# Optimization experiments

Measured on AMD Instinct MI355X. Metric: run time of the kernel, lower is better.

## Reference

```python
"""Hybrid chunk-causal streaming-encoder block (Hymba-style parallel head groups).

One trunk layer (DEPTH = 1), over all SEQ positions at once:
  mod  = SiLU(c) @ W_ada + b_ada -> adaLN (shift, scale, gate) for the mixer and the FFN sub-layer
  h    = RMSNorm(x) * (1 + scale) + shift
  P    = h @ W_in  (single combined input projection; columns partitioned as
         [conv B | conv C | conv h | MLA q-latent | MLA kv-latent | MLA rotary key])
  conv group : B * causal_depthwise_conv3(C * h_conv)           (D_MODEL/2 channels, 8 groups)
  MLA group  : multi-head latent attention, low-rank q and kv, decoupled rotary key,
               block-causal chunk mask (CHUNK = 64), swept in 128-query blocks
  x    = x + gate * W_out(concat(groupRMS(conv), groupRMS(MLA)))
  h2   = RMSNorm(x) * (1 + scale2) + shift2
  x    = x + gate2 * PEER(h2)   (product-key retrieval over 128^2 single-neuron experts)
  y    = RMSNorm(x)

Inputs: x (BATCH, SEQ, D_MODEL) f32, c (BATCH, D_MODEL) f32, per-layer weights with leading DEPTH axis.
Output: (BATCH, SEQ, D_MODEL).
"""
import jax, jax.numpy as jnp
from jax import lax
import numpy as np

D_MODEL = 2048
BATCH = 4
SEQ = 2048
DEPTH = 1

CHUNK = 64
Q_BLOCK = 128
D_CONV = D_MODEL // 2
CONV_GROUPS = 8
CONV_K = 3
QK_NOPE = 128
QK_ROPE = 64
V_HEAD = 128
MLA_HEADS = (D_MODEL // 2) // V_HEAD
D_ATTN_OUT = MLA_HEADS * V_HEAD
Q_LORA = D_MODEL // 4
KV_LORA = D_MODEL // 4
ROPE_THETA = 10000.0
D_MIX = D_CONV + D_ATTN_OUT
IN_SPLIT_SIZES = (D_CONV, D_CONV, D_CONV, Q_LORA, KV_LORA, QK_ROPE)
IN_COLS = sum(IN_SPLIT_SIZES)
PEER_HEADS = 8
PEER_N_KEYS = 128
PEER_N_EXPERTS = PEER_N_KEYS * PEER_N_KEYS
PEER_QDIM = 256
PEER_TOPK = 16
PEER_TOKEN_BLOCK = 128
N_MOD = 6
EPS = 1e-6
NEG_INF = -1e30


def rms_norm(x, g):
    x32 = x.astype(jnp.float32)
    y = x32 * lax.rsqrt(jnp.mean(x32 * x32, axis=-1, keepdims=True) + EPS)
    return (y * g.astype(jnp.float32)).astype(x.dtype)


def group_rms_norm(x, g, n_groups):
    shp = x.shape
    xg = x.reshape(shp[:-1] + (n_groups, shp[-1] // n_groups)).astype(jnp.float32)
    y = xg * lax.rsqrt(jnp.mean(xg * xg, axis=-1, keepdims=True) + EPS)
    return (y.reshape(shp) * g.astype(jnp.float32)).astype(x.dtype)


def rope_tables(seq, dim):
    inv = 1.0 / (ROPE_THETA ** (jnp.arange(0, dim, 2, dtype=jnp.float32) / dim))
    ang = jnp.arange(seq, dtype=jnp.float32)[:, None] * inv[None, :]
    return jnp.cos(ang), jnp.sin(ang)


def apply_rope(x, cos, sin):
    x32 = x.astype(jnp.float32)
    x1, x2 = jnp.split(x32, 2, axis=-1)
    out = jnp.concatenate([x1 * cos - x2 * sin, x2 * cos + x1 * sin], axis=-1)
    return out.astype(x.dtype)


def short_conv_mixer(b_gate, c_gate, h, conv_w):
    z = c_gate * h
    seq = z.shape[1]
    zp = jnp.pad(z, ((0, 0), (CONV_K - 1, 0), (0, 0)))
    y = conv_w[0] * zp[:, 0:seq]
    for k in range(1, CONV_K):
        y = y + conv_w[k] * zp[:, k:k + seq]
    return b_gate * y


def mla_attention(q_lat, kv_lat, k_rope_raw, g_q_lat, w_uq, g_kv_lat, w_ukv):
    bsz, seq, _ = q_lat.shape
    q = (rms_norm(q_lat, g_q_lat) @ w_uq).reshape(bsz, seq, MLA_HEADS, QK_NOPE + QK_ROPE)
    q_nope, q_rope = q[..., :QK_NOPE], q[..., QK_NOPE:]
    kv = (rms_norm(kv_lat, g_kv_lat) @ w_ukv).reshape(bsz, seq, MLA_HEADS, QK_NOPE + V_HEAD)
    k_nope, v = kv[..., :QK_NOPE], kv[..., QK_NOPE:]
    cos, sin = rope_tables(seq, QK_ROPE)
    q_rope = apply_rope(q_rope, cos[None, :, None, :], sin[None, :, None, :])
    k_rope = apply_rope(k_rope_raw, cos[None], sin[None])
    scale = (QK_NOPE + QK_ROPE) ** -0.5
    chunk_id = jnp.arange(seq) // CHUNK
    outs = []
    for blk in range(seq // Q_BLOCK):
        q0, q1 = blk * Q_BLOCK, (blk + 1) * Q_BLOCK
        s = (jnp.einsum('bqhd,bkhd->bhqk', q_nope[:, q0:q1], k_nope[:, :q1])
             + jnp.einsum('bqhr,bkr->bhqk', q_rope[:, q0:q1], k_rope[:, :q1])).astype(jnp.float32) * scale
        mask = chunk_id[None, :q1] <= chunk_id[q0:q1, None]
        s = jnp.where(mask, s, NEG_INF)
        p = jax.nn.softmax(s, axis=-1).astype(v.dtype)
        outs.append(jnp.einsum('bhqk,bkhd->bqhd', p, v[:, :q1]))
    o = jnp.concatenate(outs, axis=1)
    return o.reshape(bsz, seq, D_ATTN_OUT)


def peer_ffn(h, w_q, sub_keys, u_tab, v_tab):
    bsz, seq, d = h.shape
    q = (h @ w_q).reshape(bsz, seq, PEER_HEADS, 2, PEER_QDIM // 2)
    scores = jnp.einsum('bshpd,hpnd->bshpn', q, sub_keys).astype(jnp.float32)
    top_v, top_i = lax.top_k(scores, PEER_TOPK)
    cand = top_v[..., 0, :, None] + top_v[..., 1, None, :]
    cand = cand.reshape(bsz, seq, PEER_HEADS, PEER_TOPK * PEER_TOPK)
    best_v, best_i = lax.top_k(cand, PEER_TOPK)
    i1 = jnp.take_along_axis(top_i[..., 0, :], best_i // PEER_TOPK, axis=-1)
    i2 = jnp.take_along_axis(top_i[..., 1, :], best_i % PEER_TOPK, axis=-1)
    expert = i1 * PEER_N_KEYS + i2
    gate = jax.nn.softmax(best_v, axis=-1).astype(h.dtype)
    n_sel = PEER_HEADS * PEER_TOPK
    n_blk = (bsz * seq) // PEER_TOKEN_BLOCK
    hb = h.reshape(n_blk, PEER_TOKEN_BLOCK, d)
    eb = expert.reshape(n_blk, PEER_TOKEN_BLOCK, n_sel)
    gb = gate.reshape(n_blk, PEER_TOKEN_BLOCK, n_sel)

    def token_block(args):
        hx, ids, g = args
        u = u_tab[ids]
        a = jnp.einsum('td,tnd->tn', hx, u)
        act = jax.nn.gelu(a, approximate=False) * g
        return jnp.einsum('tn,tnd->td', act, v_tab[ids])

    out = lax.map(token_block, (hb, eb, gb))
    return out.reshape(bsz, seq, d)


def setup_inputs(seed: int = 0) -> dict:
    key = jax.random.key(seed)
    ks = jax.random.split(key, 20)
    f32 = jnp.float32
    nrm = lambda k, shape, s: jax.random.normal(k, shape, f32) * s
    gain = lambda k, shape: 1.0 + 0.02 * jax.random.normal(k, shape, f32)
    L = DEPTH
    return {
        'x': jax.random.normal(ks[0], (BATCH, SEQ, D_MODEL), f32),
        'c': jax.random.normal(ks[1], (BATCH, D_MODEL), f32),
        'w_ada': nrm(ks[2], (L, D_MODEL, N_MOD * D_MODEL), 0.5 * D_MODEL ** -0.5),
        'b_ada': nrm(ks[3], (L, N_MOD * D_MODEL), 0.02),
        'g_norm_mix': gain(ks[4], (L, D_MODEL)),
        'w_in': nrm(ks[5], (L, D_MODEL, IN_COLS), D_MODEL ** -0.5),
        'conv_w': nrm(ks[6], (L, CONV_K, D_CONV), CONV_K ** -0.5),
        'g_q_lat': gain(ks[7], (L, Q_LORA)),
        'w_uq': nrm(ks[8], (L, Q_LORA, MLA_HEADS * (QK_NOPE + QK_ROPE)), Q_LORA ** -0.5),
        'g_kv_lat': gain(ks[9], (L, KV_LORA)),
        'w_ukv': nrm(ks[10], (L, KV_LORA, MLA_HEADS * (QK_NOPE + V_HEAD)), KV_LORA ** -0.5),
        'g_out_conv': gain(ks[11], (L, D_CONV)),
        'g_out_attn': gain(ks[12], (L, D_ATTN_OUT)),
        'w_out': nrm(ks[13], (L, D_MIX, D_MODEL), D_MIX ** -0.5),
        'g_norm_ffn': gain(ks[14], (L, D_MODEL)),
        'peer_w_q': nrm(ks[15], (L, D_MODEL, PEER_HEADS * PEER_QDIM), D_MODEL ** -0.5),
        'peer_sub_keys': nrm(ks[16], (L, PEER_HEADS, 2, PEER_N_KEYS, PEER_QDIM // 2), (PEER_QDIM // 2) ** -0.5),
        'peer_u': nrm(ks[17], (L, PEER_N_EXPERTS, D_MODEL), D_MODEL ** -0.5),
        'peer_v': nrm(ks[18], (L, PEER_N_EXPERTS, D_MODEL), PEER_HEADS ** -0.5),
        'g_final': gain(ks[19], (D_MODEL,)),
    }


def reference(x, c, w_ada, b_ada, g_norm_mix, w_in, conv_w, g_q_lat, w_uq, g_kv_lat, w_ukv,
              g_out_conv, g_out_attn, w_out, g_norm_ffn, peer_w_q, peer_sub_keys, peer_u, peer_v, g_final):
    split_at = np.cumsum(IN_SPLIT_SIZES)[:-1].tolist()
    c_act = jax.nn.silu(c)
    for l in range(DEPTH):
        mod = c_act @ w_ada[l] + b_ada[l]
        sh_m, sc_m, gt_m, sh_f, sc_f, gt_f = [m[:, None, :] for m in jnp.split(mod, N_MOD, axis=-1)]
        h = rms_norm(x, g_norm_mix[l]) * (1 + sc_m) + sh_m
        proj = h @ w_in[l]
        b_g, c_g, h_c, q_lat, kv_lat, k_rope_raw = jnp.split(proj, split_at, axis=-1)
        conv_out = short_conv_mixer(b_g, c_g, h_c, conv_w[l])
        attn_out = mla_attention(q_lat, kv_lat, k_rope_raw, g_q_lat[l], w_uq[l],
                                 g_kv_lat[l], w_ukv[l])
        merged = jnp.concatenate([group_rms_norm(conv_out, g_out_conv[l], CONV_GROUPS),
                                  group_rms_norm(attn_out, g_out_attn[l], MLA_HEADS)], axis=-1)
        x = x + gt_m * (merged @ w_out[l])
        h2 = rms_norm(x, g_norm_ffn[l]) * (1 + sc_f) + sh_f
        x = x + gt_f * peer_ffn(h2, peer_w_q[l], peer_sub_keys[l], peer_u[l], peer_v[l])
    return rms_norm(x, g_final)
```

## Files before the change

kernel.hip:

```cpp
#include <hip/hip_runtime.h>
#include <cstdio>
#include <cstdint>

#ifndef N_LAUNCH_PER_PHASE
#define N_LAUNCH_PER_PHASE 0
#endif

#define DI __device__ __forceinline__
typedef unsigned short u16;
typedef __attribute__((ext_vector_type(8))) short bf16x8;
typedef __attribute__((ext_vector_type(16))) float f32x16;
typedef __attribute__((ext_vector_type(2))) __bf16 bf2_t;
typedef __attribute__((ext_vector_type(2))) float f2_t;
typedef __attribute__((ext_vector_type(4))) unsigned u32x4;
typedef __attribute__((ext_vector_type(2))) unsigned u32x2;
typedef __attribute__((ext_vector_type(4))) float f32x4v;
DI float4 nt_load4(const float* p) { const f32x4v t = __builtin_nontemporal_load((const f32x4v*)p); return make_float4(t[0], t[1], t[2], t[3]); }
DI void nt_store4(void* p, unsigned a, unsigned b, unsigned c, unsigned d) { const u32x4 t = {a, b, c, d}; __builtin_nontemporal_store(t, (u32x4*)p); }
#define MFMA(a, b, c) __builtin_amdgcn_mfma_f32_32x32x16_bf16((a), (b), (c), 0, 0, 0)

constexpr int T_ = 8192, D_ = 2048, S_ = 2048;
constexpr int INC = 4160;
constexpr float EPS = 1e-6f;
constexpr int NPH = 13;
// ... 33 lines not shown
static_assert((size_t)8 * T_ * 128 * 4 <= (size_t)T_ * D_ * 2, "PA alias");

constexpr int LDS_BYTES = 16 + 2 * 2 * 128 * 72 * 2 + 512;

struct Params {
  const float* in[20];
  float* out;
  char* ws;
  int ph_lo, ph_hi, coop, pad;
};

DI unsigned pk2(float a, float b) { f2_t v = {a, b}; bf2_t r = __builtin_convertvector(v, bf2_t); return __builtin_bit_cast(unsigned, r); }
DI float bflo(unsigned u) { return __uint_as_float(u << 16); }
DI float bfhi(unsigned u) { return __uint_as_float(u & 0xffff0000u); }
DI float dot2(unsigned a, unsigned b, float c) { return __builtin_amdgcn_fdot2_f32_bf16(__builtin_bit_cast(bf2_t, a), __builtin_bit_cast(bf2_t, b), c, false); }
DI float wave_sum(float v) {
#pragma unroll
  for (int o = 32; o >= 1; o >>= 1) v += __shfl_xor(v, o);
  return v;
}

#define XB_TMO      128
#define XB_XCNT(j)  (256  + 64 * (j))
#define XB_XSUB(j)  (1280 + 64 * (j))
#define XB_XGEN(j)  (2304 + 64 * (j))
#define XB_TOP      3328
#define XB_TOPGEN   3392
#define XCD_BAR_WORDS 3456
#define XB_SPIN_CAP (1u << 22)
#define LAS __attribute__((address_space(3)))
DI unsigned xb_ld(unsigned* p) { return __hip_atomic_load(p, __ATOMIC_RELAXED, __HIP_MEMORY_SCOPE_AGENT); }
DI unsigned xb_add(unsigned* p, unsigned v) { return __hip_atomic_fetch_add(p, v, __ATOMIC_RELAXED, __HIP_MEMORY_SCOPE_AGENT); }
DI unsigned xb_xcc_id() { return (unsigned)__builtin_amdgcn_s_getreg((3 << 11) | 20) & 0xFu; }
#define XB_SPIN(cond, bar) do { unsigned _sp = 0; while (cond) { __builtin_amdgcn_s_sleep(1); \
    if ((++_sp & 255u) == 0u) { if (xb_ld(&(bar)[XB_TMO])) break; if (_sp > XB_SPIN_CAP) { atomicAdd(&(bar)[XB_TMO], 1u); break; } } } } while (0)
struct XcdBarrier { unsigned* bar; unsigned x; volatile LAS unsigned* st; };
DI XcdBarrier xcd_barrier_post(unsigned* bar, volatile LAS unsigned* st) {
  XcdBarrier b; b.bar = bar; b.x = xb_xcc_id(); b.st = st;
  if (threadIdx.x == 0) (void)xb_add(&bar[XB_XCNT(b.x)], 1u);
  return b;
}
DI void xcd_barrier_complete(unsigned* bar, unsigned x, unsigned& nloc, unsigned& nx) {
  const unsigned G = gridDim.x * gridDim.y * gridDim.z;
  unsigned sum, cnt, mine, sp = 0u;
  for (;;) {
    sum = 0u; cnt = 0u; mine = 0u;
#pragma unroll
    for (unsigned j = 0; j < 16; ++j) { const unsigned c = xb_ld(&bar[XB_XCNT(j)]); sum += c; cnt += (c > 0u) ? 1u : 0u; mine = (j == x) ? c : mine; }
    if (sum == G) break;
    __builtin_amdgcn_s_sleep(1);
    if ((++sp & 255u) == 0u) { if (xb_ld(&bar[XB_TMO])) break; if (sp > XB_SPIN_CAP) { atomicAdd(&bar[XB_TMO], 1u); break; } }
  }
  nloc = mine > 0u ? mine : 1u; nx = cnt > 0u ? cnt : 1u;
}
DI void xcd_barrier(const XcdBarrier& b) {
  asm volatile("s_waitcnt vmcnt(0)" ::: "memory");
  __syncthreads();
  if (threadIdx.x == 0) {
    unsigned* bar = b.bar;
    __builtin_amdgcn_s_waitcnt(0);
    unsigned nloc = b.st[0], nx = b.st[1];
    if (nloc == 0u) { xcd_barrier_complete(bar, b.x, nloc, nx); b.st[0] = nloc; b.st[1] = nx; }
    const unsigned old = xb_add(&bar[XB_XSUB(b.x)], 1u);
    const unsigned gen = old / nloc;
    if (old + 1u == (gen + 1u) * nloc) {
      __builtin_amdgcn_fence(__ATOMIC_RELEASE, "agent");
      asm volatile("s_waitcnt vmcnt(0)" ::: "memory");
      const unsigned og = xb_add(&bar[XB_TOP], 1u);
      const unsigned tg = og / nx;
      if (og + 1u == (tg + 1u) * nx) xb_add(&bar[XB_TOPGEN], 1u);
      else XB_SPIN(xb_ld(&bar[XB_TOPGEN]) == tg, bar);
      __builtin_amdgcn_fence(__ATOMIC_ACQUIRE, "agent");
      xb_add(&bar[XB_XGEN(b.x)], 1u);
      asm volatile("s_waitcnt vmcnt(0)" ::: "memory");
    } else {
      XB_SPIN(xb_ld(&bar[XB_XGEN(b.x)]) == gen, bar);
      __builtin_amdgcn_fence(__ATOMIC_ACQUIRE, "agent");
      asm volatile("s_waitcnt vmcnt(0)" ::: "memory");
    }
  }
  __syncthreads();
}

template <bool SWAP, class Epi>
DI void gemm_tile(const u16* __restrict__ A, int lda, const u16* __restrict__ Bt, int ldb, int K, int m0, int n0, char* smem, Epi&& epi) {
  u16* As = (u16*)(smem + 16);
  u16* Bs = As + 2 * 128 * 72;
  const int tid = threadIdx.x, lane = tid & 63, w = tid >> 6, wm = w >> 1, wn = w & 1;
  const int r = lane & 31, hi = lane >> 5;
  f32x16 acc[2][2];
#pragma unroll
  for (int a = 0; a < 2; ++a)
#pragma unroll
    for (int b = 0; b < 2; ++b)
#pragma unroll
      for (int i = 0; i < 16; ++i) acc[a][b][i] = 0.f;
  const int srow = tid >> 3, skc = tid & 7;
  const u16* ag = A + (size_t)(m0 + srow) * lda + skc * 8;
  const u16* bg = Bt + (size_t)(n0 + srow) * ldb + skc * 8;
  u16* asw = As + srow * 72 + skc * 8;
  u16* bsw = Bs + srow * 72 + skc * 8;
  u32x4 ra0[4], rb0[4], ra1[4], rb1[4];
#pragma unroll
  for (int i = 0; i < 4; ++i) { ra0[i] = *(const u32x4*)(ag + (size_t)i * 32 * lda); rb0[i] = *(const u32x4*)(bg + (size_t)i * 32 * ldb); }
#pragma unroll
  for (int i = 0; i < 4; ++i) { ra1[i] = *(const u32x4*)(ag + (size_t)i * 32 * lda + 64); rb1[i] = *(const u32x4*)(bg + (size_t)i * 32 * ldb + 64); }
  __syncthreads();
#pragma unroll
  for (int i = 0; i < 4; ++i) { *(u32x4*)(asw + 32 * i * 72) = ra0[i]; *(u32x4*)(bsw + 32 * i * 72) = rb0[i]; }
  __syncthreads();
  const int KT = K >> 6;
  const u16* Asb = As + (wm * 64 + r) * 72 + hi * 8;
  const u16* Bsb = Bs + (wn * 64 + r) * 72 + hi * 8;
  auto compute = [&](int buf) __attribute__((always_inline)) {
    bf16x8 af[2][2], bfr[2][2];
    af[0][0] = *(const bf16x8*)(Asb + buf * 128 * 72);
    af[0][1] = *(const bf16x8*)(Asb + buf * 128 * 72 + 32 * 72);
    bfr[0][0] = *(const bf16x8*)(Bsb + buf * 128 * 72);
    bfr[0][1] = *(const bf16x8*)(Bsb + buf * 128 * 72 + 32 * 72);
#pragma unroll
    for (int ks = 0; ks < 4; ++ks) {
      const int c = ks & 1, n = c ^ 1;
      if (ks < 3) {
        af[n][0] = *(const bf16x8*)(Asb + buf * 128 * 72 + (ks + 1) * 16);
        af[n][1] = *(const bf16x8*)(Asb + buf * 128 * 72 + 32 * 72 + (ks + 1) * 16);
        bfr[n][0] = *(const bf16x8*)(Bsb + buf * 128 * 72 + (ks + 1) * 16);
        bfr[n][1] = *(const bf16x8*)(Bsb + buf * 128 * 72 + 32 * 72 + (ks + 1) * 16);
      }
      __builtin_amdgcn_sched_barrier(0);
#pragma unroll
      for (int mi = 0; mi < 2; ++mi)
#pragma unroll
        for (int ni = 0; ni < 2; ++ni) {
          if (SWAP) acc[mi][ni] = MFMA(bfr[c][ni], af[c][mi], acc[mi][ni]);
          else acc[mi][ni] = MFMA(af[c][mi], bfr[c][ni], acc[mi][ni]);
        }
      __builtin_amdgcn_sched_barrier(0);
    }
  };
  for (int kt = 0; kt < KT; kt += 2) {
    if (kt + 2 < KT) {
      const int k0 = (kt + 2) << 6;
#pragma unroll
      for (int i = 0; i < 4; ++i) { ra0[i] = *(const u32x4*)(ag + (size_t)i * 32 * lda + k0); rb0[i] = *(const u32x4*)(bg + (size_t)i * 32 * ldb + k0); }
    }
    compute(0);
#pragma unroll
    for (int i = 0; i < 4; ++i) { *(u32x4*)(asw + 128 * 72 + 32 * i * 72) = ra1[i]; *(u32x4*)(bsw + 128 * 72 + 32 * i * 72) = rb1[i]; }
    __syncthreads();
    if (kt + 3 < KT) {
      const int k0 = (kt + 3) << 6;
#pragma unroll
      for (int i = 0; i < 4; ++i) { ra1[i] = *(const u32x4*)(ag + (size_t)i * 32 * lda + k0); rb1[i] = *(const u32x4*)(bg + (size_t)i * 32 * ldb + k0); }
    }
    compute(1);
    if (kt + 2 < KT) {
#pragma unroll
      for (int i = 0; i < 4; ++i) { *(u32x4*)(asw + 32 * i * 72) = ra0[i]; *(u32x4*)(bsw + 32 * i * 72) = rb0[i]; }
    }
    __syncthreads();
  }
  epi(acc, m0 + wm * 64, n0 + wn * 64, r, hi);
}

DI void tile_rstd512(const u16* __restrict__ A, int lda, int m0, float* rs) {
  const int tid = threadIdx.x, row = tid >> 1, half = tid & 1;
  const uint4* p = (const uint4*)(A + (size_t)(m0 + row) * lda + half * 256);
  float ss = 0.f;
#pragma unroll 8
  for (int i = 0; i < 32; ++i) {
    uint4 v = p[i];
    ss = dot2(v.x, v.x, ss); ss = dot2(v.y, v.y, ss); ss = dot2(v.z, v.z, ss); ss = dot2(v.w, v.w, ss);
  }
  ss += __shfl_xor(ss, 1);
  if (half == 0) rs[row] = rsqrtf(ss * (1.f / 512.f) + EPS);
}

DI void transpose_item(const float* __restrict__ src, int N, int K, const float* __restrict__ scale, u16* __restrict__ dst, int tk, int tn, char* smem) {
  float* tile = (float*)(smem + 16);
  const int t = threadIdx.x;
  __syncthreads();
  {
    const int rr = t >> 4, c4 = (t & 15) * 4;
#pragma unroll
    for (int ps = 0; ps < 4; ++ps) {
      const int kk = ps * 16 + rr, k = tk * 64 + kk;
      float4 v = nt_load4(src + (size_t)k * N + tn * 64 + c4);
      const float sc = scale ? scale[k] : 1.f;
      tile[kk * 65 + c4 + 0] = v.x * sc; tile[kk * 65 + c4 + 1] = v.y * sc; tile[kk * 65 + c4 + 2] = v.z * sc; tile[kk * 65 + c4 + 3] = v.w * sc;
    }
  }
  __syncthreads();
  {
    const int n = t & 63, kc = (t >> 6) * 16;
    unsigned o[8];
#pragma unroll
    for (int j = 0; j < 8; ++j) o[j] = pk2(tile[(kc + 2 * j) * 65 + n], tile[(kc + 2 * j + 1) * 65 + n]);
    uint4* d = (uint4*)(dst + (size_t)(tn * 64 + n) * K + tk * 64 + kc);
    d[0] = make_uint4(o[0], o[1], o[2], o[3]); d[1] = make_uint4(o[4], o[5], o[6], o[7]);
  }
}

DI void convert_item(const float* __restrict__ src, u16* __restrict__ dst, size_t base) {
  const int t = threadIdx.x;
#pragma unroll
  for (int st = 0; st < 4; ++st) {
    const size_t idx = base + st * 2048 + t * 8;
    float4 a = *(const float4*)(src + idx), b = *(const float4*)(src + idx + 4);
    *(uint4*)(dst + idx) = make_uint4(pk2(a.x, a.y), pk2(a.z, a.w), pk2(b.x, b.y), pk2(b.z, b.w));
  }
}

DI float wave_max(float v) {
#pragma unroll
  for (int o = 32; o >= 1; o >>= 1) v = fmaxf(v, __shfl_xor(v, o));
  return v;
}
DI void fp8_rows_item(const float* __restrict__ src, unsigned char* __restrict__ dst, float* __restrict__ scales, int item) {
  const int lane = threadIdx.x & 63, w = threadIdx.x >> 6;
  const int row = item * 4 + w;
  const float* sr = src + (size_t)row * 2048 + lane * 16;
  float4 v[8];
  float amax = 0.f;
#pragma unroll
  for (int j = 0; j < 2; ++j)
#pragma unroll
    for (int q = 0; q < 4; ++q) {
      const float4 t = nt_load4(sr + 1024 * j + q * 4);
      v[j * 4 + q] = t;
      amax = fmaxf(amax, fmaxf(fmaxf(fabsf(t.x), fabsf(t.y)), fmaxf(fabsf(t.z), fabsf(t.w))));
    }
  amax = wave_max(amax);
  int e = 0;
  if (amax > 0.f) e = (int)floorf(log2f(384.f / amax));
  e = e < -100 ? -100 : (e > 100 ? 100 : e);
  const float sc = ldexpf(1.f, e);
  if (lane == 0) scales[row] = ldexpf(1.f, -e);
#pragma unroll
  for (int j = 0; j < 2; ++j) {
    unsigned d[4];
#pragma unroll
    for (int q = 0; q < 4; ++q) {
      const float4 t = v[j * 4 + q];
      unsigned pk = __builtin_amdgcn_cvt_pk_fp8_f32(t.x * sc, t.y * sc, 0, false);
      pk = __builtin_amdgcn_cvt_pk_fp8_f32(t.z * sc, t.w * sc, pk, true);
      d[q] = pk;
    }
    nt_store4(dst + (size_t)row * 2048 + 1024 * j + lane * 16, d[0], d[1], d[2], d[3]);
  }
}

DI unsigned pack_i8x4(float a, float b, float c, float d) {
  const int ia = __float2int_rn(a), ib = __float2int_rn(b), ic = __float2int_rn(c), id = __float2int_rn(d);
  return (unsigned)(ia & 0xff) | ((unsigned)(ib & 0xff) << 8) | ((unsigned)(ic & 0xff) << 16) | ((unsigned)id << 24);
}
DI void i8_rows_item(const float* __restrict__ src, unsigned char* __restrict__ dst, float* __restrict__ scales, int item) {
  const int lane = threadIdx.x & 63, w = threadIdx.x >> 6;
  const int row = item * 4 + w;
  const float* sr = src + (size_t)row * 2048 + lane * 16;
  float4 v[8];
  float amax = 0.f;
#pragma unroll
  for (int j = 0; j < 2; ++j)
#pragma unroll
    for (int q = 0; q < 4; ++q) {
      const float4 t = nt_load4(sr + 1024 * j + q * 4);
      v[j * 4 + q] = t;
      amax = fmaxf(amax, fmaxf(fmaxf(fabsf(t.x), fabsf(t.y)), fmaxf(fabsf(t.z), fabsf(t.w))));
    }
  amax = wave_max(amax);
  const float sc = amax > 0.f ? 127.f / amax : 0.f;
  if (lane == 0) scales[row] = amax * (1.f / 127.f);
#pragma unroll
  for (int j = 0; j < 2; ++j) {
    unsigned d[4];
#pragma unroll
    for (int q = 0; q < 4; ++q) { const float4 t = v[j * 4 + q]; d[q] = pack_i8x4(t.x * sc, t.y * sc, t.z * sc, t.w * sc); }
    nt_store4(dst + (size_t)row * 2048 + 1024 * j + lane * 16, d[0], d[1], d[2], d[3]);
  }
}

DI void mod_item(const Params& p, int item, char* smem) {
  float* cact = (float*)(smem + 16);
  float* red = cact + 4 * 512;
  const int t = threadIdx.x;
  const int cgi = item % 192, ksp = item / 192, kbase = ksp * 512;
  const float* c = p.in[1]; const float* W = p.in[2];
  float* mod = (float*)(p.ws + WS_MODP);
  __syncthreads();
  for (int i = t; i < 4 * 512; i += 256) { float v = c[(i >> 9) * 2048 + kbase + (i & 511)]; cact[i] = v / (1.f + __expf(-v)); }
  __syncthreads();
  const int cq = t & 15, kl = t >> 4, c0 = cgi * 64;
  float acc[4][4];
#pragma unroll
  for (int b = 0; b < 4; ++b)
#pragma unroll
    for (int j = 0; j < 4; ++j) acc[b][j] = 0.f;
  const float* wp = W + (size_t)(kbase + kl) * 12288 + c0 + cq * 4;
#pragma unroll 8
  for (int i = 0; i < 32; ++i) {
    const int k = kl + 16 * i;
    float4 w4 = nt_load4(wp + (size_t)i * 16 * 12288);
#pragma unroll
    for (int b = 0; b < 4; ++b) {
      const float a = cact[b * 512 + k];
      acc[b][0] += a * w4.x; acc[b][1] += a * w4.y; acc[b][2] += a * w4.z; acc[b][3] += a * w4.w;
    }
  }
#pragma unroll
  for (int b = 0; b < 4; ++b)
#pragma unroll
    for (int j = 0; j < 4; ++j) red[(kl * 16 + cq) * 17 + b * 4 + j] = acc[b][j];
  __syncthreads();
  {
    const int b = t >> 6, col = t & 63, q = col >> 2, j = col & 3;
    float s = 0.f;
#pragma unroll
    for (int k2 = 0; k2 < 16; ++k2) s += red[(k2 * 16 + q) * 17 + b * 4 + j];
    mod[(size_t)ksp * 49152 + b * 12288 + c0 + col] = s;
  }
}

constexpr int P0_MOD = 768;
constexpr int P0_TIN = 32 * 65, P0_TUQ = 8 * 24, P0_TUKV = 8 * 32, P0_TOUT = 32 * 32, P0_TWQ = 32 * 32;
constexpr int P0_SK = 32, P0_UV = 0, P0_ROPE = 32;
DI void phase0(const Params& p, char* smem) {
  constexpr int o1 = P0_MOD, o2 = o1 + P0_TIN, o3 = o2 + P0_TUQ, o4 = o3 + P0_TUKV, o5 = o4 + P0_TOUT, o6 = o5 + P0_TWQ, o7 = o6 + P0_SK, o8 = o7 + P0_UV, o9 = o8 + P0_UV, o10 = o9 + P0_ROPE;
  for (int it = blockIdx.x; it < o10; it += gridDim.x) {
    if (it < o1) mod_item(p, it, smem);
    else if (it < o2) { int j = it - o1; transpose_item(p.in[5], INC, 2048, nullptr, (u16*)(p.ws + WS_WINT), j / 65, j % 65, smem); }
    else if (it < o3) { int j = it - o2; transpose_item(p.in[8], 1536, 512, p.in[7], (u16*)(p.ws + WS_WUQT), j / 24, j % 24, smem); }
    else if (it < o4) { int j = it - o3; transpose_item(p.in[10], 2048, 512, p.in[9], (u16*)(p.ws + WS_WUKVT), j / 32, j % 32, smem); }
    else if (it < o5) { int j = it - o4; int tk = j / 32; transpose_item(p.in[13], 2048, 2048, tk < 16 ? p.in[11] : p.in[12] - 1024, (u16*)(p.ws + WS_WOUTT), tk, j % 32, smem); }
    else if (it < o6) { int j = it - o5; transpose_item(p.in[15], 2048, 2048, nullptr, (u16*)(p.ws + WS_WQT), j / 32, j % 32, smem); }
    else if (it < o7) convert_item(p.in[16], (u16*)(p.ws + WS_SK), (size_t)(it - o6) * 8192);
    else if (it < o8) fp8_rows_item(p.in[17], (unsigned char*)(p.ws + WS_U), (float*)(p.ws + WS_USC), it - o7);
    else if (it < o9) fp8_rows_item(p.in[18], (unsigned char*)(p.ws + WS_V), (float*)(p.ws + WS_VSC), it - o8);
    else {
      float2* rope = (float2*)(p.ws + WS_ROPE);
      const int base = (it - o9) * 2048;
      for (int e = threadIdx.x; e < 2048; e += 256) {
        const int idx = base + e, pos = idx >> 5, j = idx & 31;
        const float inv = 1.0f / powf(10000.0f, (float)(2 * j) / 64.0f);
        const float ang = (float)pos * inv;
        rope[idx] = make_float2(cosf(ang), sinf(ang));
      }
    }
  }
}

template <bool Q8, bool XBF>
DI void norm_rows(const float* __restrict__ X, const float* __restrict__ g, const float* mod, int bstride, u16* __restrict__ out, unsigned char* __restrict__ outq, float* __restrict__ qscale,
                  int row_start, int row_step, int row_end) {
  const int lane = threadIdx.x & 63, w = threadIdx.x >> 6;
  for (int row = row_start + w; row < row_end; row += row_step) {
    const float* xr = X + (size_t)row * D_;
    float4 v[8];
    float ss = 0.f;
#pragma unroll
    for (int j = 0; j < 8; ++j) {
      if (XBF) { const uint2 t = *(const uint2*)((const u16*)X + (size_t)row * D_ + j * 256 + lane * 4); v[j] = make_float4(bflo(t.x), bfhi(t.x), bflo(t.y), bfhi(t.y)); }
      else v[j] = *(const float4*)(xr + j * 256 + lane * 4);
      ss += v[j].x * v[j].x + v[j].y * v[j].y + v[j].z * v[j].z + v[j].w * v[j].w;
    }
    ss = wave_sum(ss);
    const float rstd = rsqrtf(ss * (1.f / D_) + EPS);
    const int b = row >> 11;
    const float* sh = mod + b * bstride;
    const float* sc = sh + 2048;
    float amax = 0.f;
#pragma unroll
    for (int j = 0; j < 8; ++j) {
      const int d = j * 256 + lane * 4;
      const float4 gg = *(const float4*)(g + d), s4 = *(const float4*)(sc + d), h4 = *(const float4*)(sh + d);
      const float o0 = v[j].x * rstd * gg.x * (1.f + s4.x) + h4.x;
      const float o1 = v[j].y * rstd * gg.y * (1.f + s4.y) + h4.y;
      const float o2 = v[j].z * rstd * gg.z * (1.f + s4.z) + h4.z;
      const float o3 = v[j].w * rstd * gg.w * (1.f + s4.w) + h4.w;
      *(uint2*)(out + (size_t)row * D_ + d) = make_uint2(pk2(o0, o1), pk2(o2, o3));
      if (Q8) { v[j] = make_float4(o0, o1, o2, o3); amax = fmaxf(amax, fmaxf(fmaxf(fabsf(o0), fabsf(o1)), fmaxf(fabsf(o2), fabsf(o3)))); }
    }
    if (Q8) {
      amax = wave_max(amax);
      const float qs = amax > 0.f ? 127.f / amax : 0.f;
      if (lane == 0) qscale[row] = amax * (1.f / 127.f);
#pragma unroll
      for (int j = 0; j < 8; ++j) *(unsigned*)(outq + (size_t)row * D_ + j * 256 + lane * 4) = pack_i8x4(v[j].x * qs, v[j].y * qs, v[j].z * qs, v[j].w * qs);
    }
  }
}
DI void phase1(const Params& p, char* smem) {
  const float* mp = (const float*)(p.ws + WS_MODP); float* mod = (float*)(p.ws + WS_MOD); const float* bias = p.in[3];
  for (int i = blockIdx.x * 256 + threadIdx.x; i < 49152; i += gridDim.x * 256)
    mod[i] = ((mp[i] + mp[49152 + i]) + mp[2 * 49152 + i]) + mp[3 * 49152 + i] + bias[i % 12288];
  const int rpb = T_ / (int)gridDim.x, row0 = (int)blockIdx.x * rpb, bb = row0 >> 11;
  float* lm = (float*)(smem + 16);
  __syncthreads();
  for (int c = threadIdx.x; c < 4096; c += 256) {
    const int src = bb * 12288 + c;
    lm[c] = ((mp[src] + mp[49152 + src]) + mp[2 * 49152 + src]) + mp[3 * 49152 + src] + bias[c];
  }
  __syncthreads();
  norm_rows<false, false>(p.in[0], p.in[4], lm, 0, (u16*)(p.ws + WS_H), nullptr, nullptr, row0, 4, row0 + rpb);
}

constexpr int CTR_TILE = 3520, CTR_CHUNK = 3584;
DI int grab(unsigned* ctr, char* smem) {
  __syncthreads();
  if (threadIdx.x == 0) *(volatile unsigned*)(smem + 8) = atomicAdd(ctr, 1u);
  __syncthreads();
  return (int)*(volatile unsigned*)(smem + 8);
}
DI void uv_chunk(const Params& p, int c) {
#pragma unroll 1
  for (int i = 0; i < 4; ++i) {
    const int item = c * 4 + i;
    if (item < 4096) i8_rows_item(p.in[17], (unsigned char*)(p.ws + WS_U), (float*)(p.ws + WS_USC), item);
    else fp8_rows_item(p.in[18], (unsigned char*)(p.ws + WS_V), (float*)(p.ws + WS_VSC), item - 4096);
  }
}
DI void phase2(const Params& p, char* smem, int rep) {
  const u16* H = (const u16*)(p.ws + WS_H); const u16* W = (const u16*)(p.ws + WS_WINT); u16* P = (u16*)(p.ws + WS_P); float* SSQ = (float*)(p.ws + WS_SSQ);
  (void)rep;
  const bool odd = (blockIdx.x & 1) != 0;
  if (odd) for (int c = blockIdx.x; c < 2048; c += gridDim.x) uv_chunk(p, c);
  for (int it = blockIdx.x; it < 64 * 32; it += gridDim.x) {
    const int tn = it / 64, tm = it % 64;
    gemm_tile<true>(H, D_, W, D_, D_, tm * 128, tn * 128, smem, [&](f32x16 (&acc)[2][2], int mb, int nb, int r, int hi) __attribute__((always_inline)) {
#pragma unroll
      for (int mi = 0; mi < 2; ++mi)
#pragma unroll
        for (int ni = 0; ni < 2; ++ni)
#pragma unroll
          for (int g = 0; g < 4; ++g) {
            const int row = mb + mi * 32 + r, col = nb + ni * 32 + hi * 4 + 8 * g;
            *(uint2*)(P + (size_t)row * INC + col) = make_uint2(pk2(acc[mi][ni][4 * g], acc[mi][ni][4 * g + 1]), pk2(acc[mi][ni][4 * g + 2], acc[mi][ni][4 * g + 3]));
          }
      if (nb >= 3072) {
#pragma unroll
        for (int mi = 0; mi < 2; ++mi) {
          float ss = 0.f;
#pragma unroll
          for (int ni = 0; ni < 2; ++ni)
#pragma unroll
            for (int i = 0; i < 16; ++i) ss += acc[mi][ni][i] * acc[mi][ni][i];
          ss += __shfl_xor(ss, 32);
          if (hi == 0) SSQ[(size_t)(mb + mi * 32 + r) * 16 + ((nb - 3072) >> 6)] = ss;
        }
      }
    });
  }
  if (!odd) for (int c = blockIdx.x; c < 2048; c += gridDim.x) uv_chunk(p, c);
}

DI void phase3(const Params& p, char* smem) {
  const u16* P = (const u16*)(p.ws + WS_P);
  u16* Q = (u16*)(p.ws + WS_Q); u16* Kb = (u16*)(p.ws + WS_K); u16* VT = (u16*)(p.ws + WS_VT); u16* MG = (u16*)(p.ws + WS_MG);
  const float2* rope = (const float2*)(p.ws + WS_ROPE); const float* SSQ = (const float*)(p.ws + WS_SSQ);
  float* rs = (float*)(smem + 16 + 2 * 2 * 128 * 72 * 2);
  constexpr int NQ = 64 * 12, NKV = 64 * 16, NKR = 1024, NCV = 1024;
  const float qscale = 0.07216878364870322f * 1.4426950408889634f;
  const int G = (int)gridDim.x, bid = (int)blockIdx.x;
  if (bid < 64) {
    for (int tm = bid; tm < 64; tm += 64) {
      gemm_tile<true>((const u16*)(p.ws + WS_H), D_, (const u16*)(p.ws + WS_WINT), D_, D_, tm * 128, 4096, smem, [&](f32x16 (&acc)[2][2], int mb, int nb, int r, int hi) __attribute__((always_inline)) {
        if (nb != 4096) return;
#pragma unroll
        for (int mi = 0; mi < 2; ++mi) {
          const int row = mb + mi * 32 + r, pos = row & (S_ - 1);
#pragma unroll
          for (int g = 0; g < 4; ++g) {
            const int j = hi * 4 + 8 * g;
            float a0[4], a1[4];
#pragma unroll
            for (int e = 0; e < 4; ++e) {
              const float2 cs = rope[pos * 32 + j + e];
              const float x1 = acc[mi][0][4 * g + e], x2 = acc[mi][1][4 * g + e];
              a0[e] = x1 * cs.x - x2 * cs.y; a1[e] = x2 * cs.x + x1 * cs.y;
            }
            const uint2 lo = make_uint2(pk2(a0[0], a0[1]), pk2(a0[2], a0[3])), hi2 = make_uint2(pk2(a1[0], a1[1]), pk2(a1[2], a1[3]));
#pragma unroll
            for (int h = 0; h < 8; ++h) { *(uint2*)(Kb + (size_t)row * 1536 + h * 192 + 128 + j) = lo; *(uint2*)(Kb + (size_t)row * 1536 + h * 192 + 160 + j) = hi2; }
          }
        }
      });
    }
  }
  const int t_begin = bid < 64 ? NQ + NKV : bid - 64, t_step = G - 64;
  for (int itx = 0; itx < 2; ++itx)
  for (int it = (itx == 0 ? t_begin : NQ + NKV + NKR + bid); it < (itx == 0 ? NQ + NKV : NQ + NKV + NKR + NCV); it += (itx == 0 ? t_step : G)) {
    if (it < NQ) {
      const int tn = it / 64, tm = it % 64;
      __syncthreads();
      if (threadIdx.x < 128) { const float4* sp = (const float4*)(SSQ + (size_t)(tm * 128 + threadIdx.x) * 16); const float4 a = sp[0], b = sp[1]; rs[threadIdx.x] = rsqrtf((((a.x + a.y) + (a.z + a.w)) + ((b.x + b.y) + (b.z + b.w))) * (1.f / 512.f) + EPS); }
      gemm_tile<true>(P + 3072, INC, (const u16*)(p.ws + WS_WUQT), 512, 512, tm * 128, tn * 128, smem, [&](f32x16 (&acc)[2][2], int mb, int nb, int r, int hi) __attribute__((always_inline)) {
        const bool is_rope = ((nb >> 6) % 3) == 2;
#pragma unroll
        for (int mi = 0; mi < 2; ++mi) {
          const int row = mb + mi * 32 + r;
          const float sc = rs[row - tm * 128] * qscale;
          const int pos = row & (S_ - 1);
#pragma unroll
          for (int g = 0; g < 4; ++g) {
            const int j = hi * 4 + 8 * g;
            float a0[4], a1[4];
#pragma unroll
            for (int e = 0; e < 4; ++e) { a0[e] = acc[mi][0][4 * g + e] * sc; a1[e] = acc[mi][1][4 * g + e] * sc; }
            if (is_rope) {
#pragma unroll
              for (int e = 0; e < 4; ++e) {
                const float2 cs = rope[pos * 32 + j + e];
                const float x1 = a0[e], x2 = a1[e];
                a0[e] = x1 * cs.x - x2 * cs.y; a1[e] = x2 * cs.x + x1 * cs.y;
              }
            }
            *(uint2*)(Q + (size_t)row * 1536 + nb + j) = make_uint2(pk2(a0[0], a0[1]), pk2(a0[2], a0[3]));
            *(uint2*)(Q + (size_t)row * 1536 + nb + 32 + j) = make_uint2(pk2(a1[0], a1[1]), pk2(a1[2], a1[3]));
          }
        }
      });
    } else if (it < NQ + NKV) {
      const int j2 = it - NQ, tn = j2 / 64, tm = j2 % 64;
      __syncthreads();
      if (threadIdx.x < 128) { const float4* sp = (const float4*)(SSQ + (size_t)(tm * 128 + threadIdx.x) * 16 + 8); const float4 a = sp[0], b = sp[1]; rs[threadIdx.x] = rsqrtf((((a.x + a.y) + (a.z + a.w)) + ((b.x + b.y) + (b.z + b.w))) * (1.f / 512.f) + EPS); }
      const int head = tn >> 1;
      if ((tn & 1) == 0) {
        gemm_tile<true>(P + 3584, INC, (const u16*)(p.ws + WS_WUKVT), 512, 512, tm * 128, tn * 128, smem, [&](f32x16 (&acc)[2][2], int mb, int nb, int r, int hi) __attribute__((always_inline)) {
#pragma unroll
          for (int mi = 0; mi < 2; ++mi) {
            const int row = mb + mi * 32 + r;
            const float sc = rs[row - tm * 128];
#pragma unroll
            for (int ni = 0; ni < 2; ++ni)
#pragma unroll
              for (int g = 0; g < 4; ++g) {
// ... 433 lines not shown
#pragma unroll
      for (int i = 0; i < 8; ++i) o[i] = f2_t{0.f, 0.f};
      const unsigned char* vb = V8 + s * 256 + l15 * 16;
#pragma unroll
      for (int batch = 0; batch < 2; ++batch) {
        int ida[16]; float aa[16];
#pragma unroll
        for (int q = 0; q < 4; ++q) {
          const int4 v = *(const int4*)(lw + g * 32 + batch * 16 + q * 4); ida[q * 4] = v.x; ida[q * 4 + 1] = v.y; ida[q * 4 + 2] = v.z; ida[q * 4 + 3] = v.w;
          const float4 f = *(const float4*)(lf + g * 32 + batch * 16 + q * 4); aa[q * 4] = f.x; aa[q * 4 + 1] = f.y; aa[q * 4 + 2] = f.z; aa[q * 4 + 3] = f.w;
        }
        u32x4 rows[16];
#pragma unroll
        for (int k = 0; k < 16; ++k) rows[k] = *(const u32x4*)(vb + (size_t)ida[k] * 2048);
#pragma unroll
        for (int k = 0; k < 16; ++k) {
          const f2_t a2 = {aa[k], aa[k]};
#pragma unroll
          for (int d = 0; d < 4; ++d) { const unsigned ww = rows[k][d]; o[2 * d] += a2 * cvt8lo(ww); o[2 * d + 1] += a2 * cvt8hi(ww); }
        }
      }
      float ov[16];
#pragma unroll
      for (int d = 0; d < 4; ++d) { ov[4 * d] = o[2 * d].x; ov[4 * d + 1] = o[2 * d].y; ov[4 * d + 2] = o[2 * d + 1].x; ov[4 * d + 3] = o[2 * d + 1].y; }
      float q8[8], q4[4];
#pragma unroll
      for (int k = 0; k < 8; ++k) q8[k] = (b5 ? ov[8 + k] : ov[k]) + __shfl_xor(b5 ? ov[k] : ov[8 + k], 32);
#pragma unroll
      for (int k = 0; k < 4; ++k) q4[k] = (b4 ? q8[4 + k] : q8[k]) + __shfl_xor(b4 ? q8[k] : q8[4 + k], 16);
      *(uint2*)(OUTP + (size_t)tok * D_ + s * 256 + l15 * 16 + 8 * b5 + 4 * b4) = make_uint2(pk2(q4[0], q4[1]), pk2(q4[2], q4[3]));
    }
  });
}

DI void phase12(const Params& p) {
  const u16* X1 = (const u16*)(p.ws + WS_X1); const u16* OUTP = (const u16*)(p.ws + WS_OUTP);
  const float* mod = (const float*)(p.ws + WS_MOD); const float* gfin = p.in[19];
  const int lane = threadIdx.x & 63, w = threadIdx.x >> 6;
  for (int row = blockIdx.x * 4 + w; row < T_; row += gridDim.x * 4) {
    const float* gt = mod + (row >> 11) * 12288 + 5 * 2048;
    float4 v[8];
    float ss = 0.f;
#pragma unroll
    for (int j = 0; j < 8; ++j) {
      const int d = j * 256 + lane * 4;
      const uint2 xb2 = *(const uint2*)(X1 + (size_t)row * D_ + d);
      const float4 xv = make_float4(bflo(xb2.x), bfhi(xb2.x), bflo(xb2.y), bfhi(xb2.y)), gv = *(const float4*)(gt + d);
      const uint2 ob = *(const uint2*)(OUTP + (size_t)row * D_ + d);
      const float4 ov = make_float4(bflo(ob.x), bfhi(ob.x), bflo(ob.y), bfhi(ob.y));
      v[j] = make_float4(xv.x + gv.x * ov.x, xv.y + gv.y * ov.y, xv.z + gv.z * ov.z, xv.w + gv.w * ov.w);
      ss += v[j].x * v[j].x + v[j].y * v[j].y + v[j].z * v[j].z + v[j].w * v[j].w;
    }
    ss = wave_sum(ss);
    const float rstd = rsqrtf(ss * (1.f / D_) + EPS);
#pragma unroll
    for (int j = 0; j < 8; ++j) {
      const int d = j * 256 + lane * 4;
      const float4 gv = *(const float4*)(gfin + d);
      { const f32x4v t = {v[j].x * rstd * gv.x, v[j].y * rstd * gv.y, v[j].z * rstd * gv.z, v[j].w * rstd * gv.w}; __builtin_nontemporal_store(t, (f32x4v*)(p.out + (size_t)row * D_ + d)); }
    }
  }
}

DI void phase6(const Params& p) {
  norm_rows<true, true>((const float*)(p.ws + WS_X1), p.in[14], (const float*)(p.ws + WS_MOD) + 3 * 2048, 12288, (u16*)(p.ws + WS_H), (unsigned char*)(p.ws + WS_H2Q), (float*)(p.ws + WS_HSC), (int)blockIdx.x * 4, (int)gridDim.x * 4, T_);
}

__global__ void __launch_bounds__(256, 2) mega(Params p) {
  extern __shared__ __attribute__((aligned(16))) char smem[];
  XcdBarrier xb;
  const bool multi = (p.ph_hi - p.ph_lo) > 1;
  if (multi) {
    if (threadIdx.x == 0) *(uint4*)smem = make_uint4(0u, 0u, 0u, 0u);
    __syncthreads();
    xb = xcd_barrier_post((unsigned*)(p.ws + WS_BAR), (volatile LAS unsigned*)smem);
  }
#ifndef PHMASK
#define PHMASK 0x1fff
#endif
#ifndef REPMASK
#define REPMASK 0
#endif
  int rep = 0;
#define RUN_PHASE(n, call) if (p.ph_lo <= (n) && (n) < p.ph_hi) { \
    if ((n) > p.ph_lo) { xcd_barrier(xb); } \
    if (PHMASK & (1 << (n))) { call; if (REPMASK & (1 << (n))) { xcd_barrier(xb); rep = 1; call; rep = 0; } } }
  RUN_PHASE(0, phase0(p, smem))
  RUN_PHASE(1, phase1(p, smem))
#ifdef BARX
  for (int i = 0; i < BARX; ++i) xcd_barrier(xb);
#endif
  RUN_PHASE(2, phase2(p, smem, rep))
  RUN_PHASE(3, phase3(p, smem))
  RUN_PHASE(4, phase4(p, smem))
  RUN_PHASE(5, phase5(p, smem))
  RUN_PHASE(6, phase6(p))
  RUN_PHASE(7, phase7(p, smem))
  RUN_PHASE(8, phase8(p, smem))
  RUN_PHASE(9, phase9(p, smem, rep))
  RUN_PHASE(10, phase10(p))
  RUN_PHASE(11, phase11(p, smem, rep))
  RUN_PHASE(12, phase12(p))
}

extern "C" void kernel_launch(void* const* d_in, const int* in_sizes, int n_in, void* d_out, int out_size, void* d_ws, size_t ws_size, hipStream_t stream) {
  static int grid = 0;
  if (grid == 0) {
    if (n_in != 20 || ws_size < WS_END) { fprintf(stderr, "kernel_launch: unexpected n_in %d / ws_size %zu (need %zu)\n", n_in, ws_size, (size_t)WS_END); grid = -1; return; }
    int dev = 0, cus = 0, per_cu = 0;
    hipGetDevice(&dev);
    hipDeviceGetAttribute(&cus, hipDeviceAttributeMultiprocessorCount, dev);
    hipFuncSetAttribute((const void*)mega, hipFuncAttributeMaxDynamicSharedMemorySize, LDS_BYTES);
    hipOccupancyMaxActiveBlocksPerMultiprocessor(&per_cu, (const void*)mega, 256, LDS_BYTES);
    if (per_cu < 1) { fprintf(stderr, "kernel_launch: occupancy query says %d\n", per_cu); per_cu = 1; }
    if (per_cu > 2) per_cu = 2;
    grid = cus * per_cu;
    fprintf(stderr, "kernel_launch: grid %d (%d per CU)\n", grid, per_cu);
  }
  if (grid < 0) return;
  Params p{};
  for (int i = 0; i < 20; ++i) p.in[i] = (const float*)d_in[i];
  p.out = (float*)d_out; p.ws = (char*)d_ws;
#if N_LAUNCH_PER_PHASE
  p.coop = 0;
  for (int ph = 0; ph < NPH; ++ph) {
    p.ph_lo = ph; p.ph_hi = ph + 1;
    hipLaunchKernelGGL(mega, dim3(grid), dim3(256), LDS_BYTES, stream, p);
  }
#else
  hipMemsetAsync((char*)d_ws + WS_BAR, 0, WS_MOD, stream);
  p.coop = 0; p.ph_lo = 0; p.ph_hi = NPH;
  void* args[] = {&p};
  hipError_t e = hipLaunchCooperativeKernel((const void*)mega, dim3(grid), dim3(256), args, LDS_BYTES, stream);
  if (e != hipSuccess) fprintf(stderr, "cooperative launch failed: %s (grid %d)\n", hipGetErrorString(e), grid);
#endif
}
```

Baseline: 1.140 ms.

## Fill barrier wait time with PEER U/V quantization work via dynamic work-stealing

Moves the int8/fp8 quantization of the PEER expert tables out of a fixed slot in phase 2. It now runs as background work that blocks claim through an atomic counter while they spin at grid barriers for phases 1-7, and any leftover is drained after phase 7. The aim is to turn idle barrier-wait time into useful memory-bound work rather than lengthening phase 2. In exchange, barrier waits now involve extra block-wide syncs per poll, and late-arriving blocks may be held up by background chunks.

After: 1.122 ms. About the same (-1.6%).

```diff
diff --git a/kernel.hip b/kernel.hip
--- a/kernel.hip
+++ b/kernel.hip
@@ -139,6 +139,59 @@
   __syncthreads();
 }
 
+template <class BG>
+DI void xcd_barrier_bg(const XcdBarrier b, char* smem, BG bg) {
+  asm volatile("s_waitcnt vmcnt(0)" ::: "memory");
+  __syncthreads();
+  volatile unsigned* sst = (volatile unsigned*)(smem + 12);
+  unsigned mygen = 0u;
+  if (threadIdx.x == 0) {
+    unsigned* bar = b.bar;
+    __builtin_amdgcn_s_waitcnt(0);
+    unsigned nloc = b.st[0], nx = b.st[1];
+    if (nloc == 0u) { xcd_barrier_complete(bar, b.x, nloc, nx); b.st[0] = nloc; b.st[1] = nx; }
+    const unsigned old = xb_add(&bar[XB_XSUB(b.x)], 1u);
+    const unsigned gen = old / nloc;
+    mygen = gen;
+    if (old + 1u == (gen + 1u) * nloc) {
+      __builtin_amdgcn_fence(__ATOMIC_RELEASE, "agent");
+      asm volatile("s_waitcnt vmcnt(0)" ::: "memory");
+      const unsigned og = xb_add(&bar[XB_TOP], 1u);
+      const unsigned tg = og / nx;
+      if (og + 1u == (tg + 1u) * nx) xb_add(&bar[XB_TOPGEN], 1u);
+      else XB_SPIN(xb_ld(&bar[XB_TOPGEN]) == tg, bar);
+      __builtin_amdgcn_fence(__ATOMIC_ACQUIRE, "agent");
+      xb_add(&bar[XB_XGEN(b.x)], 1u);
+      asm volatile("s_waitcnt vmcnt(0)" ::: "memory");
+      *sst = 1u;
+    } else {
+      *sst = 0u;
+    }
+  }
+  __syncthreads();
+  if (*sst == 0u) {
+    bool more = true;
+    unsigned polls = 0u;
+    for (;;) {
+      if (threadIdx.x == 0) {
+        bool rel = xb_ld(&b.bar[XB_XGEN(b.x)]) != mygen;
+        if (!rel && (++polls & 1023u) == 0u) { if (xb_ld(&b.bar[XB_TMO])) rel = true; else if (polls > XB_SPIN_CAP) { atomicAdd(&b.bar[XB_TMO], 1u); rel = true; } }
+        *sst = rel ? 2u : 0u;
+      }
+      __syncthreads();
+      const unsigned stv = *sst;
+      if (stv == 2u) break;
+      if (more) more = bg(); else __builtin_amdgcn_s_sleep(2);
+      __syncthreads();
+    }
+    if (threadIdx.x == 0) {
+      __builtin_amdgcn_fence(__ATOMIC_ACQUIRE, "agent");
+      asm volatile("s_waitcnt vmcnt(0)" ::: "memory");
+    }
+    __syncthreads();
+  }
+}
+
 template <bool SWAP, class Epi>
 DI void gemm_tile(const u16* __restrict__ A, int lda, const u16* __restrict__ Bt, int ldb, int K, int m0, int n0, char* smem, Epi&& epi) {
   u16* As = (u16*)(smem + 16);
@@ -277,15 +330,15 @@
   const int lane = threadIdx.x & 63, w = threadIdx.x >> 6;
   const int row = item * 4 + w;
   const float* sr = src + (size_t)row * 2048 + lane * 16;
-  float4 v[8];
+  f32x4v v[8];
   float amax = 0.f;
 #pragma unroll
   for (int j = 0; j < 2; ++j)
 #pragma unroll
     for (int q = 0; q < 4; ++q) {
-      const float4 t = nt_load4(sr + 1024 * j + q * 4);
+      const f32x4v t = __builtin_nontemporal_load((const f32x4v*)(sr + 1024 * j + q * 4));
       v[j * 4 + q] = t;
-      amax = fmaxf(amax, fmaxf(fmaxf(fabsf(t.x), fabsf(t.y)), fmaxf(fabsf(t.z), fabsf(t.w))));
+      amax = fmaxf(amax, fmaxf(fmaxf(fabsf(t[0]), fabsf(t[1])), fmaxf(fabsf(t[2]), fabsf(t[3]))));
     }
   amax = wave_max(amax);
   int e = 0;
@@ -298,9 +351,9 @@
     unsigned d[4];
 #pragma unroll
     for (int q = 0; q < 4; ++q) {
-      const float4 t = v[j * 4 + q];
-      unsigned pk = __builtin_amdgcn_cvt_pk_fp8_f32(t.x * sc, t.y * sc, 0, false);
-      pk = __builtin_amdgcn_cvt_pk_fp8_f32(t.z * sc, t.w * sc, pk, true);
+      const f32x4v t = v[j * 4 + q];
+      unsigned pk = __builtin_amdgcn_cvt_pk_fp8_f32(t[0] * sc, t[1] * sc, 0, false);
+      pk = __builtin_amdgcn_cvt_pk_fp8_f32(t[2] * sc, t[3] * sc, pk, true);
       d[q] = pk;
     }
     nt_store4(dst + (size_t)row * 2048 + 1024 * j + lane * 16, d[0], d[1], d[2], d[3]);
@@ -315,15 +368,15 @@
   const int lane = threadIdx.x & 63, w = threadIdx.x >> 6;
   const int row = item * 4 + w;
   const float* sr = src + (size_t)row * 2048 + lane * 16;
-  float4 v[8];
+  f32x4v v[8];
   float amax = 0.f;
 #pragma unroll
   for (int j = 0; j < 2; ++j)
 #pragma unroll
     for (int q = 0; q < 4; ++q) {
-      const float4 t = nt_load4(sr + 1024 * j + q * 4);
+      const f32x4v t = __builtin_nontemporal_load((const f32x4v*)(sr + 1024 * j + q * 4));
       v[j * 4 + q] = t;
-      amax = fmaxf(amax, fmaxf(fmaxf(fabsf(t.x), fabsf(t.y)), fmaxf(fabsf(t.z), fabsf(t.w))));
+      amax = fmaxf(amax, fmaxf(fmaxf(fabsf(t[0]), fabsf(t[1])), fmaxf(fabsf(t[2]), fabsf(t[3]))));
     }
   amax = wave_max(amax);
   const float sc = amax > 0.f ? 127.f / amax : 0.f;
@@ -332,8 +385,46 @@
   for (int j = 0; j < 2; ++j) {
     unsigned d[4];
 #pragma unroll
-    for (int q = 0; q < 4; ++q) { const float4 t = v[j * 4 + q]; d[q] = pack_i8x4(t.x * sc, t.y * sc, t.z * sc, t.w * sc); }
+    for (int q = 0; q < 4; ++q) { const f32x4v t = v[j * 4 + q]; d[q] = pack_i8x4(t[0] * sc, t[1] * sc, t[2] * sc, t[3] * sc); }
     nt_store4(dst + (size_t)row * 2048 + 1024 * j + lane * 16, d[0], d[1], d[2], d[3]);
+  }
+}
+
+DI void conv_rows_item(const float* __restrict__ src, unsigned char* __restrict__ dst, float* __restrict__ scales, int item, bool i8) {
+  const int lane = threadIdx.x & 63, w = threadIdx.x >> 6;
+  const int row = item * 4 + w;
+  const float* sr = src + (size_t)row * 2048 + lane * 16;
+  f32x4v v[8];
+  float amax = 0.f;
+#pragma unroll
+  for (int j = 0; j < 2; ++j)
+#pragma unroll
+    for (int q = 0; q < 4; ++q) {
+      const f32x4v t = __builtin_nontemporal_load((const f32x4v*)(sr + 1024 * j + q * 4));
+      v[j * 4 + q] = t;
+      amax = fmaxf(amax, fmaxf(fmaxf(fabsf(t[0]), fabsf(t[1])), fmaxf(fabsf(t[2]), fabsf(t[3]))));
+    }
+  amax = wave_max(amax);
+  int e = 0;
+  if (amax > 0.f) e = (int)floorf(log2f(384.f / amax));
+  e = e < -100 ? -100 : (e > 100 ? 100 : e);
+  const float sc = i8 ? (amax > 0.f ? 127.f / amax : 0.f) : ldexpf(1.f, e);
+  const float inv = i8 ? amax * (1.f / 127.f) : ldexpf(1.f, -e);
+  if (lane == 0) scales[row] = inv;
+#pragma unroll
+  for (int j = 0; j < 2; ++j) {
+    unsigned d0, d1, d2, d3;
+    {
+      const f32x4v t0 = v[j * 4] * sc, t1 = v[j * 4 + 1] * sc, t2 = v[j * 4 + 2] * sc, t3 = v[j * 4 + 3] * sc;
+      if (i8) { d0 = pack_i8x4(t0[0], t0[1], t0[2], t0[3]); d1 = pack_i8x4(t1[0], t1[1], t1[2], t1[3]); d2 = pack_i8x4(t2[0], t2[1], t2[2], t2[3]); d3 = pack_i8x4(t3[0], t3[1], t3[2], t3[3]); }
+      else {
+        d0 = __builtin_amdgcn_cvt_pk_fp8_f32(t0[2], t0[3], __builtin_amdgcn_cvt_pk_fp8_f32(t0[0], t0[1], 0, false), true);
+        d1 = __builtin_amdgcn_cvt_pk_fp8_f32(t1[2], t1[3], __builtin_amdgcn_cvt_pk_fp8_f32(t1[0], t1[1], 0, false), true);
+        d2 = __builtin_amdgcn_cvt_pk_fp8_f32(t2[2], t2[3], __builtin_amdgcn_cvt_pk_fp8_f32(t2[0], t2[1], 0, false), true);
+        d3 = __builtin_amdgcn_cvt_pk_fp8_f32(t3[2], t3[3], __builtin_amdgcn_cvt_pk_fp8_f32(t3[0], t3[1], 0, false), true);
+      }
+    }
+    nt_store4(dst + (size_t)row * 2048 + 1024 * j + lane * 16, d0, d1, d2, d3);
   }
 }
 
@@ -479,8 +570,6 @@
 DI void phase2(const Params& p, char* smem, int rep) {
   const u16* H = (const u16*)(p.ws + WS_H); const u16* W = (const u16*)(p.ws + WS_WINT); u16* P = (u16*)(p.ws + WS_P); float* SSQ = (float*)(p.ws + WS_SSQ);
   (void)rep;
-  const bool odd = (blockIdx.x & 1) != 0;
-  if (odd) for (int c = blockIdx.x; c < 2048; c += gridDim.x) uv_chunk(p, c);
   for (int it = blockIdx.x; it < 64 * 32; it += gridDim.x) {
     const int tn = it / 64, tm = it % 64;
     gemm_tile<true>(H, D_, W, D_, D_, tm * 128, tn * 128, smem, [&](f32x16 (&acc)[2][2], int mb, int nb, int r, int hi) __attribute__((always_inline)) {
@@ -507,7 +596,6 @@
       }
     });
   }
-  if (!odd) for (int c = blockIdx.x; c < 2048; c += gridDim.x) uv_chunk(p, c);
 }
 
 DI void phase3(const Params& p, char* smem) {
@@ -1107,9 +1195,22 @@
 #define REPMASK 0
 #endif
   int rep = 0;
+  constexpr int CTR_BG = 3776, BG_CHUNKS = 4096;
+  auto bg_unit = [&]() __attribute__((always_inline)) -> bool {
+    const int c = grab((unsigned*)(p.ws + WS_BAR) + CTR_BG, smem);
+    if (c >= BG_CHUNKS) return false;
+#pragma unroll 1
+    for (int i = 0; i < 2; ++i) {
+      const int item = c * 2 + i;
+      const bool isu = item < 4096;
+      conv_rows_item(isu ? p.in[17] : p.in[18], (unsigned char*)(p.ws + (isu ? WS_U : WS_V)), (float*)(p.ws + (isu ? WS_USC : WS_VSC)), isu ? item : item - 4096, isu);
+    }
+    return true;
+  };
 #define RUN_PHASE(n, call) if (p.ph_lo <= (n) && (n) < p.ph_hi) { \
-    if ((n) > p.ph_lo) { xcd_barrier(xb); } \
-    if (PHMASK & (1 << (n))) { call; if (REPMASK & (1 << (n))) { xcd_barrier(xb); rep = 1; call; rep = 0; } } }
+    if ((n) > p.ph_lo) { if ((n) <= 7) xcd_barrier_bg(xb, smem, bg_unit); else xcd_barrier(xb); } \
+    if (PHMASK & (1 << (n))) { call; if (REPMASK & (1 << (n))) { xcd_barrier(xb); rep = 1; call; rep = 0; } } \
+    if ((n) == 7) { while (bg_unit()) {} } }
   RUN_PHASE(0, phase0(p, smem))
   RUN_PHASE(1, phase1(p, smem))
 #ifdef BARX
```
